# Kernel tuning notes

Measured on AMD Instinct MI355X. Metric: run time of the kernel, lower is better.

## Reference

```python
"""Hybrid bidirectional encoder block (Hymba-style parallel head groups), applied to two request groups with shared weights.

Per layer (pre-RMSNorm, plain residual adds):
  h = h + 1/2 * SwiGLU_1(RMSNorm(h))                       (macaron first half-step)
  u = RMSNorm(h) @ W_in                                     (single combined projection, columns partitioned)
      -> [q (4 heads x 2 x 64) | k (4 x 2 x 64) | v (4 x 128)] for differential attention
      -> [512 channels] for the multi-scale pooling mixer (4 groups of 128, windows 2/4/8/16)
  h = h + concat(diff_attn_out, pool_out) @ W_out           (single output projection)
  h = h + 1/2 * SwiGLU_2(RMSNorm(h))                       (macaron second half-step)
Final RMSNorm. 16 learned meta tokens are prepended before the first layer and dropped at the end.
T5 bucketed relative-position bias (32 buckets/head, one table shared by all layers) is added to both
softmax maps of the differential attention.

Inputs:  x_prompt (BATCH, SEQ, D_MODEL), x_sample (DEC_BATCH, DEC_SEQ, D_MODEL), weights.
Outputs: (y_prompt (BATCH, SEQ, D_MODEL), y_sample (DEC_BATCH, DEC_SEQ, D_MODEL)).
"""
import math
import jax, jax.numpy as jnp
from jax import lax

D_MODEL = 1024
BATCH = 16
SEQ = 2048
DEPTH = 1
DEC_BATCH = 8
DEC_SEQ = 8192

N_META = 16
ATTN_WIDTH = D_MODEL // 2
POOL_WIDTH = D_MODEL // 2
MIX_WIDTH = ATTN_WIDTH + POOL_WIDTH
N_ATTN_HEADS = 4
ATTN_DV = ATTN_WIDTH // N_ATTN_HEADS
ATTN_DQK = ATTN_DV // 2
QK_COLS = N_ATTN_HEADS * 2 * ATTN_DQK
POOL_WINDOWS = (2, 4, 8, 16)
N_POOL_GROUPS = len(POOL_WINDOWS)
POOL_GROUP = POOL_WIDTH // N_POOL_GROUPS
IN_COLS = 2 * QK_COLS + ATTN_WIDTH + POOL_WIDTH
D_FF = 2816
N_BUCKETS = 32
MAX_DISTANCE = 128
Q_BLOCK = 128
EPS = 1e-6


def _rmsnorm(x, g):
    xf = x.astype(jnp.float32)
    y = xf * lax.rsqrt(jnp.mean(xf * xf, axis=-1, keepdims=True) + EPS)
    return (y * g.astype(jnp.float32)).astype(x.dtype)


def _swiglu(x, w_gate, w_up, w_down):
    return (jax.nn.silu(x @ w_gate) * (x @ w_up)) @ w_down


def _rel_bucket(rel):
    half = N_BUCKETS // 2
    max_exact = half // 2
    ret = jnp.where(rel > 0, half, 0)
    n = jnp.abs(rel)
    nf = jnp.maximum(n, 1).astype(jnp.float32)
    large = max_exact + (jnp.log(nf / max_exact) / math.log(MAX_DISTANCE / max_exact)
                         * (half - max_exact)).astype(jnp.int32)
    large = jnp.minimum(large, half - 1)
    return ret + jnp.where(n < max_exact, n, large)


def _diff_attention(q, k, v, lam, bias_table):
    B, L = q.shape[0], q.shape[1]
    nb = -(-L // Q_BLOCK)
    Lp = nb * Q_BLOCK
    qp = jnp.pad(q, ((0, 0), (0, Lp - L), (0, 0), (0, 0), (0, 0)))
    qb = qp.reshape(B, nb, Q_BLOCK, N_ATTN_HEADS, 2, ATTN_DQK).transpose(1, 0, 2, 3, 4, 5)
    qpos = jnp.arange(Lp, dtype=jnp.int32).reshape(nb, Q_BLOCK)
    kpos = jnp.arange(L, dtype=jnp.int32)
    scale = ATTN_DQK ** -0.5

    def block(args):
        q_blk, pos = args
        bucket = _rel_bucket(kpos[None, :] - pos[:, None])
        bias = jnp.take(bias_table, bucket, axis=0).astype(jnp.float32)
        bias = bias.transpose(2, 0, 1)
        logits = jnp.einsum('bqhcd,bkhcd->bhcqk', q_blk, k).astype(jnp.float32) * scale
        logits = logits + bias[None, :, None]
        p = jax.nn.softmax(logits, axis=-1)
        a = p[:, :, 0] - lam * p[:, :, 1]
        return jnp.einsum('bhqk,bkhd->bqhd', a.astype(v.dtype), v)

    o = lax.map(block, (qb, qpos))
    o = o.transpose(1, 0, 2, 3, 4).reshape(B, Lp, N_ATTN_HEADS, ATTN_DV)
    return o[:, :L]


def _pool_mixer(u, pool_w, pool_scale):
    B, L = u.shape[0], u.shape[1]
    ug = u.reshape(B, L, N_POOL_GROUPS, POOL_GROUP)
    pos = jnp.arange(L, dtype=jnp.int32)
    outs = []
    for g, w in enumerate(POOL_WINDOWS):
        xg = ug[:, :, g].astype(jnp.float32)
        cs = jnp.concatenate([jnp.zeros((B, 1, POOL_GROUP), jnp.float32),
                              jnp.cumsum(xg, axis=1)], axis=1)
        lo = jnp.clip(pos - w // 2, 0, L)
        hi = jnp.clip(pos + w // 2, 0, L)
        cnt = (hi - lo).astype(jnp.float32)[None, :, None]
        mean = (jnp.take(cs, hi, axis=1) - jnp.take(cs, lo, axis=1)) / cnt
        outs.append((mean - xg).astype(u.dtype))
    pooled = jnp.stack(outs, axis=2)
    mixed = jnp.einsum('blgc,gcd->blgd', pooled, pool_w)
    return mixed.reshape(B, L, POOL_WIDTH) * pool_scale


def _encode(x, meta_tokens, rel_bias_table,
            norm_ffn1, ffn1_w_gate, ffn1_w_up, ffn1_w_down,
            norm_mix, w_in, lambda_q1, lambda_k1, lambda_q2, lambda_k2, subln_gain,
            pool_w, pool_scale, w_out,
            norm_ffn2, ffn2_w_gate, ffn2_w_up, ffn2_w_down, norm_final):
    B = x.shape[0]
    meta = jnp.broadcast_to(meta_tokens[None].astype(x.dtype), (B, N_META, D_MODEL))
    h = jnp.concatenate([meta, x], axis=1)
    L = h.shape[1]
    for l in range(DEPTH):
        lambda_init = 0.8 - 0.6 * math.exp(-0.3 * l)
        h = h + 0.5 * _swiglu(_rmsnorm(h, norm_ffn1[l]), ffn1_w_gate[l], ffn1_w_up[l], ffn1_w_down[l])
        u = _rmsnorm(h, norm_mix[l]) @ w_in[l]
        q = u[..., :QK_COLS].reshape(B, L, N_ATTN_HEADS, 2, ATTN_DQK)
        k = u[..., QK_COLS:2 * QK_COLS].reshape(B, L, N_ATTN_HEADS, 2, ATTN_DQK)
        v = u[..., 2 * QK_COLS:2 * QK_COLS + ATTN_WIDTH].reshape(B, L, N_ATTN_HEADS, ATTN_DV)
        p_in = u[..., 2 * QK_COLS + ATTN_WIDTH:]
        lam = (jnp.exp(jnp.sum(lambda_q1[l].astype(jnp.float32) * lambda_k1[l].astype(jnp.float32)))
               - jnp.exp(jnp.sum(lambda_q2[l].astype(jnp.float32) * lambda_k2[l].astype(jnp.float32)))
               + lambda_init)
        o = _diff_attention(q, k, v, lam, rel_bias_table)
        o = _rmsnorm(o, subln_gain[l]) * (1.0 - lambda_init)
        attn_out = o.reshape(B, L, ATTN_WIDTH)
        pool_out = _pool_mixer(p_in, pool_w[l], pool_scale[l])
        h = h + jnp.concatenate([attn_out, pool_out], axis=-1) @ w_out[l]
        h = h + 0.5 * _swiglu(_rmsnorm(h, norm_ffn2[l]), ffn2_w_gate[l], ffn2_w_up[l], ffn2_w_down[l])
    h = _rmsnorm(h, norm_final)
    return h[:, N_META:]


def setup_inputs(seed: int = 0) -> dict:
    key = jax.random.key(seed)
    ks = jax.random.split(key, 32)
    f32 = jnp.float32

    def nrm(k, shape, scale):
        return jax.random.normal(k, shape, f32) * scale

    def gain(k, shape):
        return 1.0 + 0.02 * jax.random.normal(k, shape, f32)

    return {
        "x_prompt": nrm(ks[0], (BATCH, SEQ, D_MODEL), 1.0),
        "x_sample": nrm(ks[1], (DEC_BATCH, DEC_SEQ, D_MODEL), 1.0),
        "meta_tokens": nrm(ks[2], (N_META, D_MODEL), 1.0),
        "rel_bias_table": nrm(ks[3], (N_BUCKETS, N_ATTN_HEADS), 0.5),
        "norm_ffn1": gain(ks[4], (DEPTH, D_MODEL)),
        "ffn1_w_gate": nrm(ks[5], (DEPTH, D_MODEL, D_FF), D_MODEL ** -0.5),
        "ffn1_w_up": nrm(ks[6], (DEPTH, D_MODEL, D_FF), D_MODEL ** -0.5),
        "ffn1_w_down": nrm(ks[7], (DEPTH, D_FF, D_MODEL), D_FF ** -0.5),
        "norm_mix": gain(ks[8], (DEPTH, D_MODEL)),
        "w_in": nrm(ks[9], (DEPTH, D_MODEL, IN_COLS), D_MODEL ** -0.5),
        "lambda_q1": nrm(ks[10], (DEPTH, ATTN_DQK), 0.1),
        "lambda_k1": nrm(ks[11], (DEPTH, ATTN_DQK), 0.1),
        "lambda_q2": nrm(ks[12], (DEPTH, ATTN_DQK), 0.1),
        "lambda_k2": nrm(ks[13], (DEPTH, ATTN_DQK), 0.1),
        "subln_gain": gain(ks[14], (DEPTH, ATTN_DV)),
        "pool_w": nrm(ks[15], (DEPTH, N_POOL_GROUPS, POOL_GROUP, POOL_GROUP), POOL_GROUP ** -0.5),
        "pool_scale": 1.0 + 0.1 * jax.random.normal(ks[16], (DEPTH, POOL_WIDTH), f32),
        "w_out": nrm(ks[17], (DEPTH, MIX_WIDTH, D_MODEL), MIX_WIDTH ** -0.5),
        "norm_ffn2": gain(ks[18], (DEPTH, D_MODEL)),
        "ffn2_w_gate": nrm(ks[19], (DEPTH, D_MODEL, D_FF), D_MODEL ** -0.5),
        "ffn2_w_up": nrm(ks[20], (DEPTH, D_MODEL, D_FF), D_MODEL ** -0.5),
        "ffn2_w_down": nrm(ks[21], (DEPTH, D_FF, D_MODEL), D_FF ** -0.5),
        "norm_final": gain(ks[22], (D_MODEL,)),
    }


def reference(x_prompt, x_sample, meta_tokens, rel_bias_table,
              norm_ffn1, ffn1_w_gate, ffn1_w_up, ffn1_w_down,
              norm_mix, w_in, lambda_q1, lambda_k1, lambda_q2, lambda_k2, subln_gain,
              pool_w, pool_scale, w_out,
              norm_ffn2, ffn2_w_gate, ffn2_w_up, ffn2_w_down, norm_final):
    y_prompt = _encode(x_prompt, meta_tokens, rel_bias_table,
                       norm_ffn1, ffn1_w_gate, ffn1_w_up, ffn1_w_down,
                       norm_mix, w_in, lambda_q1, lambda_k1, lambda_q2, lambda_k2, subln_gain,
                       pool_w, pool_scale, w_out,
                       norm_ffn2, ffn2_w_gate, ffn2_w_up, ffn2_w_down, norm_final)
    y_sample = _encode(x_sample, meta_tokens, rel_bias_table,
                       norm_ffn1, ffn1_w_gate, ffn1_w_up, ffn1_w_down,
                       norm_mix, w_in, lambda_q1, lambda_k1, lambda_q2, lambda_k2, subln_gain,
                       pool_w, pool_scale, w_out,
                       norm_ffn2, ffn2_w_gate, ffn2_w_up, ffn2_w_down, norm_final)
    return (y_prompt, y_sample)
```

## Files before the change

### kernel.hip

```cpp
#include <hip/hip_runtime.h>
#include <hip/hip_cooperative_groups.h>
#include <cstdio>
#include <cstdint>
namespace cg = cooperative_groups;

#ifndef MK_MULTI
#define MK_MULTI 0
#endif

#define LAS __attribute__((address_space(3)))
typedef unsigned short bf16_t;
typedef short bf16x8 __attribute__((ext_vector_type(8)));
typedef float f32x4 __attribute__((ext_vector_type(4)));
typedef float f32x16 __attribute__((ext_vector_type(16)));
typedef unsigned u32x4 __attribute__((ext_vector_type(4)));
typedef unsigned u32x2 __attribute__((ext_vector_type(2)));

constexpr int D = 1024, FF = 2816, NMETA = 16;
constexpr int NB1 = 16, S1 = 2048, NB2 = 8, S2 = 8192;
constexpr int L1 = S1 + NMETA, L2 = S2 + NMETA;
constexpr int M1 = NB1 * L1, M2 = NB2 * L2;
constexpr int MTOK = M1 + M2;
constexpr int MPAD = 98816;
constexpr int NOUT_ROWS = NB1 * S1 + NB2 * S2;
constexpr int NREAL = NOUT_ROWS, META0 = NREAL;
constexpr float EPS = 1e-6f;
constexpr float LOG2E = 1.4426950408889634f;
constexpr float C2 = 0.125f * LOG2E;
constexpr float SSQ_SCALE = 1048576.0f;

constexpr size_t MiB = 1u << 20;
constexpr size_t WS_CTL = 0;
constexpr size_t WS_BAR = 512 * 1024;
constexpr size_t WS_SSQ = 1 * MiB;
constexpr size_t WS_WGU1 = 8 * MiB, WS_WD1 = 20 * MiB, WS_WIN = 26 * MiB, WS_WOUT = 30 * MiB, WS_WGU2 = 32 * MiB, WS_WD2 = 44 * MiB;
constexpr size_t WS_H = 50 * MiB;
constexpr size_t WS_BIG = 243 * MiB;
constexpr size_t WS_U3 = WS_BIG;
constexpr size_t WS_VT = WS_BIG + (size_t)MPAD * 1536 * 2;
constexpr size_t WS_MIX = WS_VT + (size_t)512 * MPAD * 2;
constexpr size_t WS_H8 = WS_MIX + (size_t)MPAD * 1024 * 2;
constexpr size_t WS_WGU1_8 = WS_H8 + (size_t)MPAD * 1024, WS_WGU2_8 = WS_WGU1_8 + (size_t)2 * FF * D;
constexpr size_t WS_WD1_8 = WS_WGU2_8 + (size_t)2 * FF * D, WS_WD2_8 = WS_WD1_8 + (size_t)D * FF;
constexpr size_t WS_END = WS_WD2_8 + (size_t)D * FF;
constexpr size_t WS_HFFM = 128 * 1024;
constexpr float W8_SCALE = 64.0f, HFF8_SCALE = 8.0f, WD8_SCALE = 128.0f;
static_assert(WS_H + (size_t)MPAD * 2048 <= WS_BIG && WS_BIG + (size_t)MPAD * FF * 2 <= WS_H8, "ws map");
static_assert(WS_END <= 1024 * MiB, "ws map exceeds 1 GiB");

__device__ __forceinline__ unsigned cvt_pk_bf16(float lo, float hi) { unsigned r; asm volatile("v_cvt_pk_bf16_f32 %0, %1, %2" : "=v"(r) : "v"(lo), "v"(hi)); return r; }
typedef int i32x4 __attribute__((ext_vector_type(4)));
typedef int i32x8 __attribute__((ext_vector_type(8)));
__device__ __forceinline__ float clamp8(float v) { return __builtin_fminf(__builtin_fmaxf(v, -448.0f), 448.0f); }
__device__ __forceinline__ unsigned pk4_fp8(float a, float b, float c, float d) { int w = 0; w = __builtin_amdgcn_cvt_pk_fp8_f32(clamp8(a), clamp8(b), w, false); w = __builtin_amdgcn_cvt_pk_fp8_f32(clamp8(c), clamp8(d), w, true); return (unsigned)w; }
__device__ __forceinline__ float bf_lo(unsigned u) { return __uint_as_float(u << 16); }
__device__ __forceinline__ float bf_hi(unsigned u) { return __uint_as_float(u & 0xffff0000u); }
__device__ __forceinline__ float rstd_of(const unsigned long long* ssq, int row) { return rsqrtf((float)ssq[row] * (1.0f / (SSQ_SCALE * 1024.0f)) + EPS); }
__device__ __forceinline__ float wave_sum(float v) {
#pragma unroll
    for (int o = 1; o < 64; o <<= 1) v += __shfl_xor(v, o);
    return v;
}

namespace pg8 {
constexpr int BM = 256, BK = 64, HALF = 128, HTB = HALF * BK * 2, STAGE_BYTES = 8 * HTB, NXCD = 8, WGM = 8;
__host__ __device__ __forceinline__ int lds_byte(int r, int c) { const int st = (r >> 4) * 2 + (c >> 5), rr = r & 15, cc = c & 31, ob = rr * 64 + cc * 2; return st * 1024 + (ob ^ (((ob >> 9) & 1) << 5)); }
__host__ __device__ __forceinline__ void stage_rc(int b, int& R, int& C) { const int st = b / 1024, sb = b % 1024, swz = sb ^ (((sb >> 9) & 1) << 5); R = (st >> 1) * 16 + swz / 64; C = (st & 1) * 32 + (swz % 64) / 2; }
__host__ __device__ __forceinline__ int perm32(int rho) { const int n = rho >> 4, i = rho & 15; return 8 * (i >> 2) + 4 * n + (i & 3); }

struct Unit { int pm, pn; };
template <bool F8> struct FragSel { typedef bf16x8 type; };
template <> struct FragSel<true> { typedef i32x8 type; };
struct Gemm { const bf16_t* A; const bf16_t* Bt; int M, N, K; };

struct StaticOrder {
    int nM, nN, nwg, G, c;
    __host__ __device__ void init(int M, int N, int G_, int c_) { nM = M / BM; nN = N / BM; nwg = nM * nN; G = G_; c = c_; }
    __host__ __device__ bool next(int i, Unit& u) const {
        const long L = (long)i * G + c; if (L >= nwg) return false;
        int wgid = (int)L; { const int q = nwg / NXCD, r = nwg % NXCD, xcd = wgid % NXCD, off = wgid / NXCD; wgid = (xcd < r ? xcd * (q + 1) : r * (q + 1) + (xcd - r) * q) + off; }
        const int nig = WGM * nN, gid = wgid / nig, fm = gid * WGM, gsz = (nM - fm) < WGM ? (nM - fm) : WGM;
        u.pm = fm + ((wgid % nig) % gsz); u.pn = (wgid % nig) / gsz; return true;
    }
};

template <class Epi, class Sched, bool F8 = false>
__device__ __forceinline__ void gemm_phase(LAS unsigned char* lds, const Gemm g, const Sched& S, const Epi& E) {
    int tid = threadIdx.x; asm volatile("" : "+v"(tid));
    const int wid = __builtin_amdgcn_readfirstlane(tid >> 6), lane = tid & 63, wr = wid >> 2, wc = wid & 3, fr = lane & 15, fq = lane >> 4;
    using FragT = typename FragSel<F8>::type; constexpr int NKF = F8 ? 1 : 2;
    unsigned sc1 = 0x7F7F7F7Fu; asm volatile("" : "+v"(sc1));
    const int K = g.K, nt = K / BK;
    unsigned voffA[2], voffB[2];
#pragma unroll
    for (int i = 0; i < 2; ++i) { int R, C; stage_rc(tid * 16 + i * 8192, R, C); const int Rb = (R & ~31) + perm32(R & 31);
        voffA[i] = (unsigned)(R * K + C) * 2u; voffB[i] = (unsigned)(Rb * K + C) * 2u; }
    asm volatile("" : "+v"(voffA[0]), "+v"(voffA[1]), "+v"(voffB[0]), "+v"(voffB[1]));
    const size_t kstep = (size_t)(BK * 2);
    const size_t hstep = (size_t)HALF * K * 2;
    const size_t tstep = 2 * hstep;
    const unsigned ldsw = (unsigned)wid * 1024u;
    const int aoff = lds_byte(wr * 64 + fr, fq * 8), boff = lds_byte(wc * 32 + fr, fq * 8);
#define PG8_SA(b, h) (((b) * 2 + (h)) * HTB)
#define PG8_SB(b, h) ((4 + (b) * 2 + (h)) * HTB)
#define PG8_STAGE(bufoff, gbase, voff) do { _Pragma("unroll") for (int _i = 0; _i < 2; ++_i) \
        __builtin_amdgcn_global_load_lds((const unsigned*)((const char*)(gbase) + (voff)[_i]), (LAS unsigned*)(lds + (bufoff) + ldsw + _i * 8192), 16, 0, 0); } while (0)
#define PG8_LD1(dst, addr) do { if constexpr (F8) { dst[0] = __builtin_shufflevector(*(const LAS i32x4*)(addr), *(const LAS i32x4*)((addr) + 1024), 0, 1, 2, 3, 4, 5, 6, 7); } \
        else { _Pragma("unroll") for (int k = 0; k < NKF; ++k) dst[k] = *(const LAS FragT*)((addr) + k * 1024); } } while (0)
#define PG8_LDA(dst, b, h) do { _Pragma("unroll") for (int m = 0; m < 4; ++m) PG8_LD1(dst[m], lds + PG8_SA(b, h) + aoff + m * 2048); } while (0)
#define PG8_LDB(dst, b, h) do { _Pragma("unroll") for (int n = 0; n < 2; ++n) PG8_LD1(dst[n], lds + PG8_SB(b, h) + boff + n * 2048); } while (0)
#define PG8_MMA(ai, bj, At, Bt) do { __builtin_amdgcn_s_setprio(1); _Pragma("unroll") for (int m = 0; m < 4; ++m) _Pragma("unroll") for (int n = 0; n < 2; ++n) { \
        if constexpr (F8) { asm volatile("v_mfma_scale_f32_16x16x128_f8f6f4 %0, %1, %2, %0, %3, %3 op_sel_hi:[0,0,0]" : "+v"(acc[ai][bj][m][n]) : "v"(Bt[n][0]), "v"(At[m][0]), "v"(sc1)); } \
        else { _Pragma("unroll") for (int k = 0; k < 2; ++k) acc[ai][bj][m][n] = __builtin_amdgcn_mfma_f32_16x16x32_bf16(Bt[n][k], At[m][k], acc[ai][bj][m][n], 0, 0, 0); } } \
        __builtin_amdgcn_s_setprio(0); } while (0)
#define PG8_WAIT_V(n) asm volatile("s_waitcnt vmcnt(" #n ")" ::: "memory")
#define PG8_WAIT_L(n) asm volatile("s_waitcnt lgkmcnt(" #n ")" ::: "memory")
#define PG8_BAR __builtin_amdgcn_s_barrier()
#define PG8_SCHED __builtin_amdgcn_sched_barrier(0)
    Unit cur, nxt; int ui = 0;
    if (!S.next(0, cur)) return;
    f32x4 acc[2][2][4][2];
#pragma unroll
    for (int a = 0; a < 2; ++a)
#pragma unroll
        for (int b = 0; b < 2; ++b)
#pragma unroll
            for (int m = 0; m < 4; ++m)
// ... 38 lines not shown
                for (int m = 0; m < 4; ++m)
#pragma unroll
                    for (int n = 0; n < 2; ++n) acc[a][b][m][n] = (f32x4){0.f, 0.f, 0.f, 0.f};
        cur = nxt; cA = nA; cB = nB; ++ui;
        if (wr == 1) PG8_BAR;
    }
    PG8_WAIT_V(0);
    PG8_BAR;
#undef PG8_SA
#undef PG8_SB
#undef PG8_STAGE
#undef PG8_LDA
#undef PG8_LD1
#undef PG8_LDB
#undef PG8_MMA
#undef PG8_WAIT_V
#undef PG8_WAIT_L
#undef PG8_BAR
#undef PG8_SCHED
}

__device__ __forceinline__ float silu_mul(float g, float u) { return g * __builtin_amdgcn_rcpf(1.0f + __builtin_amdgcn_exp2f(-g * LOG2E)) * u; }
struct EpiGateUp {
    static constexpr bool PREF = true;
    unsigned char* O; const unsigned long long* ssq; float wsc;
    __device__ __forceinline__ void prefetch(unsigned long long (&pf)[8], const Unit& u, int wr, int fr) const {
        const int row0 = u.pm * BM + wr * 64 + fr;
#pragma unroll
        for (int ai = 0; ai < 2; ++ai)
#pragma unroll
            for (int m = 0; m < 4; ++m) pf[ai * 4 + m] = ssq[row0 + ai * HALF + m * 16];
    }
    __device__ __forceinline__ void operator()(const f32x4 (&acc)[2][2][4][2], const Unit& u, int wr, int wc, int fr, int fq, const unsigned long long (&pf)[8]) const {
        const int row0 = u.pm * BM + wr * 64 + fr, col0 = u.pn * HALF + wc * 32 + 8 * fq;
#pragma unroll
        for (int ai = 0; ai < 2; ++ai)
#pragma unroll
            for (int m = 0; m < 4; ++m) { const int row = row0 + ai * HALF + m * 16; const float rs = rsqrtf((float)pf[ai * 4 + m] * (1.0f / (SSQ_SCALE * 1024.0f)) + EPS) * wsc;
                const f32x4 g0 = acc[ai][0][m][0] * rs, g1 = acc[ai][0][m][1] * rs, u0 = acc[ai][1][m][0] * rs, u1 = acc[ai][1][m][1] * rs;
                u32x2 w; w.x = pk4_fp8(silu_mul(g0[0], u0[0]) * HFF8_SCALE, silu_mul(g0[1], u0[1]) * HFF8_SCALE, silu_mul(g0[2], u0[2]) * HFF8_SCALE, silu_mul(g0[3], u0[3]) * HFF8_SCALE);
                w.y = pk4_fp8(silu_mul(g1[0], u1[0]) * HFF8_SCALE, silu_mul(g1[1], u1[1]) * HFF8_SCALE, silu_mul(g1[2], u1[2]) * HFF8_SCALE, silu_mul(g1[3], u1[3]) * HFF8_SCALE);
                *(u32x2*)(O + (size_t)row * FF + col0) = w; }
    }
};
struct EpiResid {
    static constexpr bool PREF = false;
    bf16_t* H; unsigned long long* ssq_out; unsigned char* H8; float asc;
    __device__ __forceinline__ void operator()(const f32x4 (&acc)[2][2][4][2], const Unit& u, int wr, int wc, int fr, int fq) const {
        const int row0 = u.pm * BM + wr * 64 + fr, col0 = u.pn * BM + wc * 32 + 8 * fq;
#pragma unroll
        for (int ai = 0; ai < 2; ++ai)
#pragma unroll
            for (int m = 0; m < 4; ++m) { const int row = row0 + ai * HALF + m * 16; float ss = 0.f;
#pragma unroll
                for (int bj = 0; bj < 2; ++bj) { bf16_t* p = H + (size_t)row * D + col0 + bj * HALF; const u32x4 hv = *(const u32x4*)p;
                    const f32x4 a0 = acc[ai][bj][m][0] * asc, a1 = acc[ai][bj][m][1] * asc;
                    const float v0 = bf_lo(hv.x) + a0[0], v1 = bf_hi(hv.x) + a0[1], v2 = bf_lo(hv.y) + a0[2], v3 = bf_hi(hv.y) + a0[3];
                    const float v4 = bf_lo(hv.z) + a1[0], v5 = bf_hi(hv.z) + a1[1], v6 = bf_lo(hv.w) + a1[2], v7 = bf_hi(hv.w) + a1[3];
                    ss += (v0 * v0 + v1 * v1) + (v2 * v2 + v3 * v3) + (v4 * v4 + v5 * v5) + (v6 * v6 + v7 * v7);
                    u32x4 w; w.x = cvt_pk_bf16(v0, v1); w.y = cvt_pk_bf16(v2, v3); w.z = cvt_pk_bf16(v4, v5); w.w = cvt_pk_bf16(v6, v7);
                    *(u32x4*)p = w;
                    if (H8) { u32x2 w8; w8.x = pk4_fp8(v0, v1, v2, v3); w8.y = pk4_fp8(v4, v5, v6, v7); *(u32x2*)(H8 + (size_t)row * D + col0 + bj * HALF) = w8; } }
                ss += __shfl_xor(ss, 16); ss += __shfl_xor(ss, 32);
                if (fq == 0) atomicAdd(ssq_out + row, (unsigned long long)(ss * SSQ_SCALE + 0.5f)); }
    }
};
struct EpiRowScale {
    static constexpr bool PREF = false;
    bf16_t* O; int ldc; const unsigned long long* ssq;
    __device__ __forceinline__ void operator()(const f32x4 (&acc)[2][2][4][2], const Unit& u, int wr, int wc, int fr, int fq) const {
        const int row0 = u.pm * BM + wr * 64 + fr, col0 = u.pn * BM + wc * 32 + 8 * fq;
#pragma unroll
        for (int ai = 0; ai < 2; ++ai)
#pragma unroll
            for (int m = 0; m < 4; ++m) { const int row = row0 + ai * HALF + m * 16; const float rs = rstd_of(ssq, row);
#pragma unroll
                for (int bj = 0; bj < 2; ++bj) { const f32x4 v0 = acc[ai][bj][m][0] * rs, v1 = acc[ai][bj][m][1] * rs;
                    u32x4 w; w.x = cvt_pk_bf16(v0[0], v0[1]); w.y = cvt_pk_bf16(v0[2], v0[3]); w.z = cvt_pk_bf16(v1[0], v1[1]); w.w = cvt_pk_bf16(v1[2], v1[3]);
                    *(u32x4*)(O + (size_t)row * ldc + col0 + bj * HALF) = w; } }
    }
};
struct EpiColScale {
    static constexpr bool PREF = false;
    bf16_t* O; int ldc; const unsigned long long* ssq;
    __device__ __forceinline__ void operator()(const f32x4 (&acc)[2][2][4][2], const Unit& u, int wr, int wc, int fr, int fq) const {
        const int row0 = u.pm * BM + wr * 64 + fr, col0 = u.pn * BM + wc * 32 + 8 * fq;
#pragma unroll
        for (int bj = 0; bj < 2; ++bj) {
            float rs[8];
#pragma unroll
            for (int j = 0; j < 8; ++j) rs[j] = rstd_of(ssq, col0 + bj * HALF + j);
#pragma unroll
            for (int ai = 0; ai < 2; ++ai)
#pragma unroll
                for (int m = 0; m < 4; ++m) { const int row = row0 + ai * HALF + m * 16; const f32x4 v0 = acc[ai][bj][m][0], v1 = acc[ai][bj][m][1];
                    u32x4 w; w.x = cvt_pk_bf16(v0[0] * rs[0], v0[1] * rs[1]); w.y = cvt_pk_bf16(v0[2] * rs[2], v0[3] * rs[3]);
                    w.z = cvt_pk_bf16(v1[0] * rs[4], v1[1] * rs[5]); w.w = cvt_pk_bf16(v1[2] * rs[6], v1[3] * rs[7]);
                    *(u32x4*)(O + (size_t)row * ldc + col0 + bj * HALF) = w; }
        }
    }
};
}

template <int MODE>
__device__ __forceinline__ void tr2_item(const float* __restrict__ W, int ldw, int k0, int n0, bf16_t* __restrict__ WT, unsigned char* __restrict__ WT8, int ldt, int dst_row0, int dst_k0,
                                         const float* __restrict__ ks, float cs, float cs8, LAS float* scr, int lane) {
    f32x4 v[16];
#pragma unroll
    for (int i = 0; i < 16; ++i) { const int r = 2 * i + (lane >> 5); v[i] = *(const f32x4*)(W + (size_t)(k0 + r) * ldw + n0 + (lane & 31) * 4); }
#pragma unroll
    for (int i = 0; i < 16; ++i) { const int r = 2 * i + (lane >> 5); const float sc = ks ? ks[k0 + r] : 1.0f; LAS float* d = scr + r * 129 + (lane & 31) * 4;
        d[0] = v[i].x * sc; d[1] = v[i].y * sc; d[2] = v[i].z * sc; d[3] = v[i].w * sc; }
    asm volatile("s_waitcnt lgkmcnt(0)" ::: "memory");
    if constexpr (MODE != 0) { const int c = lane & 1;
#pragma unroll
        for (int j = 0; j < 4; ++j) { const int n = (lane >> 1) + 32 * j; const LAS float* s = scr + (16 * c) * 129 + n;
            u32x4 o; o.x = pk4_fp8(s[0 * 129] * cs8, s[1 * 129] * cs8, s[2 * 129] * cs8, s[3 * 129] * cs8); o.y = pk4_fp8(s[4 * 129] * cs8, s[5 * 129] * cs8, s[6 * 129] * cs8, s[7 * 129] * cs8);
            o.z = pk4_fp8(s[8 * 129] * cs8, s[9 * 129] * cs8, s[10 * 129] * cs8, s[11 * 129] * cs8); o.w = pk4_fp8(s[12 * 129] * cs8, s[13 * 129] * cs8, s[14 * 129] * cs8, s[15 * 129] * cs8);
            *(u32x4*)(WT8 + (size_t)(dst_row0 + n) * ldt + dst_k0 + k0 + 16 * c) = o; }
    }
    if constexpr (MODE != 1) { const int c = lane & 3;
#pragma unroll
        for (int j = 0; j < 8; ++j) { const int n = (lane >> 2) + 16 * j; const LAS float* s = scr + (8 * c) * 129 + n;
            u32x4 o; o.x = cvt_pk_bf16(s[0 * 129] * cs, s[1 * 129] * cs); o.y = cvt_pk_bf16(s[2 * 129] * cs, s[3 * 129] * cs); o.z = cvt_pk_bf16(s[4 * 129] * cs, s[5 * 129] * cs); o.w = cvt_pk_bf16(s[6 * 129] * cs, s[7 * 129] * cs);
            *(u32x4*)(WT + (size_t)(dst_row0 + n) * ldt + dst_k0 + k0 + 8 * c) = o; }
    }
    asm volatile("s_waitcnt lgkmcnt(0)" ::: "memory");
}

struct Args { const float* in[23]; float* out; unsigned char* ws; int ph_lo, ph_hi; };

__device__ __forceinline__ void prologue(const Args& a, LAS unsigned char* lds, int gw, int NGW, int lane, int wave) {
    asm volatile("" : "+v"(lane));
    unsigned char* ws = a.ws;
    LAS float* scr = (LAS float*)(lds + wave * 16512);
    bf16_t* WGU1 = (bf16_t*)(ws + WS_WGU1); bf16_t* WD1 = (bf16_t*)(ws + WS_WD1); bf16_t* WIN = (bf16_t*)(ws + WS_WIN); bf16_t* WOUT = (bf16_t*)(ws + WS_WOUT);
    constexpr int I_GU = (D / 32) * (FF / 128), I_DN = (FF / 32) * (D / 128), I_IN = (D / 32) * (2048 / 128), I_OUT = (512 / 32) * (D / 128);
    constexpr int NITEMS = 6 * I_GU + I_IN + I_OUT;
    static_assert(I_GU == I_DN, "item counts");
#ifdef PROBE_DUP_W
    for (int rep_ = 0; rep_ < 2; ++rep_)
#endif
    for (int it = gw; it < NITEMS; it += NGW) {
        int r = it;
        if (r < 6 * I_GU) {
            const int which = r / I_GU; r -= which * I_GU; const int layer = which / 3, kind = which % 3;
            if (kind < 2) { const int nblk = FF / 128, kb = r / nblk, nb = r % nblk, n0 = nb * 128; const int drow = nb * 256 + kind * 128;
                if (layer) tr2_item<1>(a.in[19 + kind], FF, kb * 32, n0, nullptr, ws + WS_WGU2_8, D, drow, 0, a.in[18], 1.0f, W8_SCALE, scr, lane);
                else tr2_item<2>(a.in[5 + kind], FF, kb * 32, n0, WGU1, ws + WS_WGU1_8, D, drow, 0, a.in[4], 1.0f, W8_SCALE, scr, lane);
            } else { const int nblk = D / 128, kb = r / nblk, nb = r % nblk, n0 = nb * 128;
                if (layer) tr2_item<1>(a.in[21], D, kb * 32, n0, nullptr, ws + WS_WD2_8, FF, n0, 0, nullptr, 0.5f, 0.5f * WD8_SCALE, scr, lane);
                else tr2_item<2>(a.in[7], D, kb * 32, n0, WD1, ws + WS_WD1_8, FF, n0, 0, nullptr, 0.5f, 0.5f * WD8_SCALE, scr, lane); }
            continue;
        }
        r -= 6 * I_GU;
        if (r < I_IN) { const int nblk = 2048 / 128, kb = r / nblk, nb = r % nblk, n0 = nb * 128;
            const int drow = n0 < 1024 ? n0 : (n0 < 1536 ? n0 + 512 : n0 - 512);
            tr2_item<0>(a.in[9], 2048, kb * 32, n0, WIN, nullptr, D, drow, 0, a.in[8], n0 < 512 ? C2 : 1.0f, 0.f, scr, lane); continue; }
        r -= I_IN;
        { const int nblk = D / 128, kb = r / nblk, nb = r % nblk, n0 = nb * 128;
          tr2_item<0>(a.in[17], D, kb * 32, n0, WOUT, nullptr, D, n0, 0, nullptr, 1.0f, 0.f, scr, lane); }
    }
    for (int it = gw; it < 2048; it += NGW) {
        const int g = it >> 9, nb = (it >> 5) & 15, cb = it & 31, n = nb * 64 + lane;
        const float* pw = a.in[15] + (size_t)(g * 128 + cb * 4) * 128; const float* ps = a.in[16] + g * 128; const float* wo = a.in[17] + (size_t)(512 + g * 128) * D + n;
        float acc[4] = {0.f, 0.f, 0.f, 0.f};
#pragma unroll 32
        for (int d = 0; d < 128; ++d) { const float w = wo[(size_t)d * D] * ps[d];
#pragma unroll
            for (int c = 0; c < 4; ++c) acc[c] += pw[c * 128 + d] * w; }
        u32x2 o0; o0.x = cvt_pk_bf16(acc[0], acc[1]); o0.y = cvt_pk_bf16(acc[2], acc[3]);
        *(u32x2*)(WOUT + (size_t)n * D + 512 + g * 128 + cb * 4) = o0;
    }
    bf16_t* H = (bf16_t*)(ws + WS_H); unsigned long long* SSQ = (unsigned long long*)(ws + WS_SSQ);
    for (int row0 = gw * 4; row0 < MPAD; row0 += NGW * 4) {
        f32x4 v[4][4];
#pragma unroll
        for (int i = 0; i < 4; ++i) { const int row = row0 + i;
            if (row < NREAL + NMETA) { const float* src = row < NB1 * S1 ? a.in[0] + (size_t)row * D : (row < NREAL ? a.in[1] + (size_t)(row - NB1 * S1) * D : a.in[2] + (size_t)(row - NREAL) * D);
#pragma unroll
                for (int j = 0; j < 4; ++j) v[i][j] = ((const f32x4*)src)[lane + 64 * j];
            } else {
#pragma unroll
                for (int j = 0; j < 4; ++j) v[i][j] = (f32x4){0.f, 0.f, 0.f, 0.f};
            } }
#pragma unroll
        for (int i = 0; i < 4; ++i) { const int row = row0 + i; float s = 0.f;
#pragma unroll
            for (int j = 0; j < 4; ++j) s += (v[i][j].x * v[i][j].x + v[i][j].y * v[i][j].y) + (v[i][j].z * v[i][j].z + v[i][j].w * v[i][j].w);
            s = wave_sum(s);
            u32x2* o8 = (u32x2*)(H + (size_t)row * D) + lane;
#pragma unroll
            for (int j = 0; j < 4; ++j) { u32x2 w; w.x = cvt_pk_bf16(v[i][j].x, v[i][j].y); w.y = cvt_pk_bf16(v[i][j].z, v[i][j].w); o8[64 * j] = w;
                ((unsigned*)(ws + WS_H8 + (size_t)row * D))[lane + 64 * j] = pk4_fp8(v[i][j].x, v[i][j].y, v[i][j].z, v[i][j].w); }
            if (lane == 0) { SSQ[row] = (unsigned long long)(s * SSQ_SCALE + 0.5f); SSQ[131072 + row] = 0ull; SSQ[2 * 131072 + row] = 0ull; SSQ[3 * 131072 + row] = 0ull; } }
    }
    if (gw == 0 && lane < 16) ((unsigned*)(ws + WS_CTL))[lane * 64] = 0u;
    if (blockIdx.x == 0) { for (int i = threadIdx.x; i < 257; i += 512) ((unsigned*)(ws + WS_BAR))[64 * i] = 0u; }
    {
        static_assert((size_t)NREAL * FF <= (size_t)(META0 + NMETA) * 1536 * 2, "hff (fp8, real rows only) must end below the zeroed U3 rows");
        bf16_t* U3z = (bf16_t*)(ws + WS_U3) + (size_t)(META0 + NMETA) * 1536; bf16_t* VTz = (bf16_t*)(ws + WS_VT) + META0 + NMETA;
        const u32x4 z4 = (u32x4){0u, 0u, 0u, 0u};
        for (int i = gw * 64 + lane; i < 48 * 1536 / 8; i += NGW * 64) *(u32x4*)(U3z + (size_t)i * 8) = z4;
        for (int i = gw * 64 + lane; i < 512 * 6; i += NGW * 64) *(u32x4*)(VTz + (size_t)(i / 6) * MPAD + (i % 6) * 8) = z4;
    }
}

__device__ __forceinline__ void pool_acc(float (&sum)[8], const u32x4 x, float sgn) {
    sum[0] += sgn * bf_lo(x.x); sum[1] += sgn * bf_hi(x.x); sum[2] += sgn * bf_lo(x.y); sum[3] += sgn * bf_hi(x.y);
    sum[4] += sgn * bf_lo(x.z); sum[5] += sgn * bf_hi(x.z); sum[6] += sgn * bf_lo(x.w); sum[7] += sgn * bf_hi(x.w); }
__device__ __forceinline__ void pool_phase(const bf16_t* __restrict__ U3, bf16_t* __restrict__ MIX, int gw, int NGW, int lane) {
    asm volatile("" : "+v"(lane));
    constexpr int NTASK = NREAL / 8;
    const int g = lane >> 4, w2 = 1 << g, col = lane * 8;
    const u32x4 z4 = (u32x4){0u, 0u, 0u, 0u};
    const bf16_t* xcol = U3 + 1024 + col;
    for (int task = gw; task < NTASK; task += NGW) {
        const int r0 = task * 8; int seqbase, L;
        if (r0 < NB1 * S1) { seqbase = r0 & ~(S1 - 1); L = L1; } else { seqbase = NB1 * S1 + ((r0 - NB1 * S1) & ~(S2 - 1)); L = L2; }
        const int t0 = r0 - seqbase + NMETA;
#define XROW(tt) (xcol + (size_t)((tt) < NMETA ? META0 + (tt) : seqbase + (tt) - NMETA) * 1536)
        u32x4 wv[16];
#pragma unroll
        for (int j = 0; j < 16; ++j) { const int tt = t0 - 8 + j; wv[j] = (j >= 8 - w2 && j < 8 + w2 && tt >= 0 && tt < L) ? *(const u32x4*)XROW(tt) : z4; }
        float sum[8];
#pragma unroll
        for (int e = 0; e < 8; ++e) sum[e] = 0.f;
#pragma unroll
        for (int j = 0; j < 16; ++j) pool_acc(sum, wv[j], 1.0f);
        u32x4 xc[8], xa[8], xs[8];
#pragma unroll
        for (int i = 0; i < 8; ++i) { const int t = t0 + i; xc[i] = *(const u32x4*)XROW(t);
            xa[i] = (t + w2 < L) ? *(const u32x4*)XROW(t + w2) : z4; xs[i] = (t - w2 >= 0) ? *(const u32x4*)XROW(t - w2) : z4; }
#pragma unroll
        for (int i = 0; i < 8; ++i) { const int t = t0 + i; const int lo = max(t - w2, 0), hi = min(t + w2, L); const float inv = 1.0f / (float)(hi - lo);
            const u32x4 x = xc[i];
            u32x4 o; o.x = cvt_pk_bf16(sum[0] * inv - bf_lo(x.x), sum[1] * inv - bf_hi(x.x)); o.y = cvt_pk_bf16(sum[2] * inv - bf_lo(x.y), sum[3] * inv - bf_hi(x.y));
            o.z = cvt_pk_bf16(sum[4] * inv - bf_lo(x.z), sum[5] * inv - bf_hi(x.z)); o.w = cvt_pk_bf16(sum[6] * inv - bf_lo(x.w), sum[7] * inv - bf_hi(x.w));
            *(u32x4*)(MIX + (size_t)(r0 + i) * D + 512 + col) = o;
            pool_acc(sum, xa[i], 1.0f); pool_acc(sum, xs[i], -1.0f); }
    }
#undef XROW
}

namespace att {
constexpr int STAGE = 32768;
constexpr int LDS_COMB = 0;
constexpr int LDS_LUT = 131072;
constexpr int LDS_MISC = 131072 + 2048;
constexpr float NEG = -1.0e30f;
constexpr int UNITS_PER_Q = 4 * 64 + 8 * 16;

__device__ __forceinline__ unsigned cvtpk(float lo, float hi) { typedef float f2 __attribute__((ext_vector_type(2))); typedef __bf16 b2 __attribute__((ext_vector_type(2)));
    f2 v = {lo, hi}; b2 b = __builtin_convertvector(v, b2); return __builtin_bit_cast(unsigned, b); }

__device__ __forceinline__ void attn_unit(LAS unsigned char* lds, const bf16_t* __restrict__ U3, const bf16_t* __restrict__ VT, bf16_t* __restrict__ MIX,
                                          const float* __restrict__ tbl, const float* __restrict__ gain, float lam, int grp, int b, int h, int qb) {
    int tid = threadIdx.x; asm volatile("" : "+v"(tid));
    const int lane = tid & 63, r32 = lane & 31, hi = lane >> 5;
    const int w = __builtin_amdgcn_readfirstlane(tid >> 6), c = w >> 2;
    const int S = grp ? S2 : S1, rowbase = grp ? NB1 * S1 + b * S2 : b * S1, NT = (S >> 6) + 1;
    const int qw0 = NMETA + qb * 128 + (w & 3) * 32, q = qw0 + r32;
    LAS float* lut = (LAS float*)(lds + LDS_LUT);
    if (tid < 257) { const int rel = tid - 128, n = rel < 0 ? -rel : rel;
        int bk = n < 8 ? n : 8 + (n >= 12) + (n >= 16) + (n >= 23) + (n >= 32) + (n >= 46) + (n >= 64) + (n >= 91);
        if (rel > 0) bk += 16;
        lut[tid] = tbl[bk * 4 + h] * LOG2E; }
    bf16x8 qr[4];
    { const bf16_t* qp = U3 + (size_t)(rowbase + q - NMETA) * 1536 + h * 128 + c * 64 + hi * 8;
#pragma unroll
      for (int d0 = 0; d0 < 4; ++d0) qr[d0] = *(const bf16x8*)(qp + d0 * 16); }
    const bf16_t* kg[2]; const bf16_t* vg[2];
#pragma unroll
    for (int i = 0; i < 2; ++i) { const int row = 4 * (i * 8 + w) + (lane >> 4), kch = (lane & 15) ^ (row & 15);
        kg[i] = U3 + (size_t)row * 1536 + 512 + h * 128 + kch * 8;
        const int rp = row, p = (lane & 15) ^ (rp & 15), dv = 2 * rp + (p >> 3), ch = p & 7;
        vg[i] = VT + (size_t)(h * 128 + dv) * MPAD + ch * 8; }
#define ATT_DMA(T, SLOT) do { LAS unsigned char* sb_ = lds + (SLOT) * STAGE + w * 1024; const int tr_ = ((T) < NT - 1) ? rowbase + (T) * 64 : META0; \
        __builtin_amdgcn_global_load_lds((const unsigned*)(kg[0] + (size_t)tr_ * 1536), (LAS unsigned*)(sb_), 16, 0, 0); \
        __builtin_amdgcn_global_load_lds((const unsigned*)(kg[1] + (size_t)tr_ * 1536), (LAS unsigned*)(sb_ + 8192), 16, 0, 0); \
        __builtin_amdgcn_global_load_lds((const unsigned*)(vg[0] + tr_), (LAS unsigned*)(sb_ + 16384), 16, 0, 0); \
        __builtin_amdgcn_global_load_lds((const unsigned*)(vg[1] + tr_), (LAS unsigned*)(sb_ + 24576), 16, 0, 0); } while (0)
    const int pi = (r32 & 0x13) | ((r32 & 4) << 1) | ((r32 & 8) >> 1);
    unsigned koff[4], voff[4];
#pragma unroll
    for (int d0 = 0; d0 < 4; ++d0) koff[d0] = pi * 256 + (((c * 8 + d0 * 2 + hi) ^ (pi & 15)) << 4);
#pragma unroll
    for (int j = 0; j < 4; ++j) voff[j] = 16384 + (r32 >> 1) * 256 + (((((r32 & 1) << 3) + 2 * j + hi) ^ (r32 >> 1)) << 4);

    ATT_DMA(0, 0); ATT_DMA(1, 1);
    asm volatile("s_waitcnt vmcnt(4)" ::: "memory");
    asm volatile("s_waitcnt lgkmcnt(0)" ::: "memory"); __builtin_amdgcn_s_barrier(); asm volatile("" ::: "memory");
    const float bL = lut[0], bR = lut[256];
    f32x16 o[4];
#pragma unroll
    for (int d0 = 0; d0 < 4; ++d0)
#pragma unroll
        for (int r = 0; r < 16; ++r) o[d0][r] = 0.f;
    float mhat = 0.f, l = 0.f;
    bf16x8 pf[4];
#pragma unroll
    for (int j = 0; j < 4; ++j) pf[j] = (bf16x8){0, 0, 0, 0, 0, 0, 0, 0};
    int slot = 0, slotp = 0, slot2 = 2;
#define SBAR() __builtin_amdgcn_sched_barrier(0)
#define EXP2(P, R) do { P[R] = __builtin_amdgcn_exp2f(P[R]); P[(R) + 1] = __builtin_amdgcn_exp2f(P[(R) + 1]); ssum += P[R]; ssum += P[(R) + 1]; asm volatile("" : "+v"(P), "+v"(ssum)); } while (0)
#define CVT8(P, B, J) do { u32x4 x_; x_.x = cvtpk(P[B], P[(B) + 1]); x_.y = cvtpk(P[(B) + 2], P[(B) + 3]); x_.z = cvtpk(P[(B) + 4], P[(B) + 5]); x_.w = cvtpk(P[(B) + 6], P[(B) + 7]); pf[J] = __builtin_bit_cast(bf16x8, x_); asm volatile("" : "+v"(pf[J])); } while (0)
#define VRD(J) do { _Pragma("unroll") for (int d0_ = 0; d0_ < 4; ++d0_) vf[(J) & 1][d0_] = *(const LAS bf16x8*)(pbuf + voff[J] + d0_ * 4096); } while (0)
#define PVM(J, D0) do { __builtin_amdgcn_s_setprio(1); o[D0] = __builtin_amdgcn_mfma_f32_32x32x16_bf16(vf[(J) & 1][D0], pf[J], o[D0], 0, 0, 0); __builtin_amdgcn_s_setprio(0); } while (0)
#define ATT_SCORES() do { \
        const float ci_ = (slow ? 0.f : (farl ? bL : bR)) - mhat; \
        _Pragma("unroll") for (int r = 0; r < 16; ++r) { p0[r] = ci_; p1[r] = ci_; } \
        { bf16x8 ka[4], kb[4]; \
          _Pragma("unroll") for (int d0 = 0; d0 < 4; ++d0) { ka[d0] = *(const LAS bf16x8*)(buf + koff[d0]); kb[d0] = *(const LAS bf16x8*)(buf + koff[d0] + 8192); } \
          SBAR(); \
          __builtin_amdgcn_s_setprio(1); \
          _Pragma("unroll") for (int d0 = 0; d0 < 4; ++d0) { p0 = __builtin_amdgcn_mfma_f32_32x32x16_bf16(ka[d0], qr[d0], p0, 0, 0, 0); p1 = __builtin_amdgcn_mfma_f32_32x32x16_bf16(kb[d0], qr[d0], p1, 0, 0, 0); } \
          __builtin_amdgcn_s_setprio(0); } \
        if (slow) { \
            _Pragma("unroll") for (int r = 0; r < 16; ++r) { const int kv = k0 + (r & 7) + 8 * hi + 16 * (r >> 3); const int rel = kv - q; \
                p0[r] += lut[min(max(rel, -128), 128) + 128]; p1[r] += lut[min(max(rel + 32, -128), 128) + 128]; \
                if (mt) { if (kv >= NMETA) p0[r] = NEG; p1[r] = NEG; } } \
        } \
    } while (0)
// ... 133 lines not shown
    asm volatile("" : "+v"(lane));
    for (int cb = blk; cb < D / 16; cb += G) {
        const f32x4 acc = meta_block(HFF, FF, WD + (size_t)cb * 16 * FF, FF, lane);
#pragma unroll
        for (int r = 0; r < 4; ++r) { const int row = META0 + 4 * (lane >> 4) + r; bf16_t* hp = H + (size_t)row * D + cb * 16 + (lane & 15);
            const float v = __uint_as_float((unsigned)*hp << 16) + acc[r]; *hp = bf16_of(v);
            float ss = v * v; ss += __shfl_xor(ss, 1); ss += __shfl_xor(ss, 2); ss += __shfl_xor(ss, 4); ss += __shfl_xor(ss, 8);
            if ((lane & 15) == 0) atomicAdd(ssq_out + row, (unsigned long long)(ss * SSQ_SCALE + 0.5f)); } }
}
__device__ __forceinline__ void meta_win(const bf16_t* H, const bf16_t* WIN, bf16_t* U3, bf16_t* VT, const unsigned long long* ssq, int blk, int G, int lane) {
    asm volatile("" : "+v"(lane));
    for (int cb = blk; cb < 2048 / 16; cb += G) {
        const f32x4 acc = meta_block(H + (size_t)META0 * D, D, WIN + (size_t)cb * 16 * D, D, lane);
#pragma unroll
        for (int r = 0; r < 4; ++r) { const int row = META0 + 4 * (lane >> 4) + r, col = cb * 16 + (lane & 15); const bf16_t v = bf16_of(acc[r] * rstd_of(ssq, row));
            if (col < 1536) U3[(size_t)row * 1536 + col] = v; else VT[(size_t)(col - 1536) * MPAD + row] = v; } }
}

__device__ __forceinline__ void flag_barrier(unsigned* bar, unsigned k) {
    asm volatile("s_waitcnt vmcnt(0)" ::: "memory");
    __syncthreads();
    if (threadIdx.x < 64) {
        const unsigned lane = threadIdx.x, G = gridDim.x;
        if (lane == 0) {
            __builtin_amdgcn_fence(__ATOMIC_RELEASE, "agent");
            asm volatile("s_waitcnt vmcnt(0)" ::: "memory");
            __hip_atomic_store(bar + 64u * (1u + blockIdx.x), k, __ATOMIC_RELAXED, __HIP_MEMORY_SCOPE_AGENT);
        }
        if (blockIdx.x == 0) {
            unsigned sp = 0;
            for (;;) {
                bool ok = true;
                for (unsigned i = lane; i < G; i += 64) ok = ok && (__hip_atomic_load(bar + 64u * (1u + i), __ATOMIC_RELAXED, __HIP_MEMORY_SCOPE_AGENT) >= k);
                if (__all(ok)) break;
                __builtin_amdgcn_s_sleep(1);
                if (++sp > (1u << 18)) break;
            }
            if (lane == 0) __hip_atomic_store(bar, k, __ATOMIC_RELAXED, __HIP_MEMORY_SCOPE_AGENT);
        }
        if (lane == 0) {
            unsigned sp = 0;
            while (__hip_atomic_load(bar, __ATOMIC_RELAXED, __HIP_MEMORY_SCOPE_AGENT) < k) { __builtin_amdgcn_s_sleep(1); if (++sp > (1u << 20)) break; }
            __builtin_amdgcn_fence(__ATOMIC_ACQUIRE, "agent");
            asm volatile("s_waitcnt vmcnt(0)" ::: "memory");
        }
    }
    __syncthreads();
}

__global__ void __launch_bounds__(512, 2) mk_fwd(Args a) {
    extern __shared__ __attribute__((aligned(16))) unsigned char lds_raw[];
    LAS unsigned char* lds = (LAS unsigned char*)lds_raw;
    cg::grid_group grid = cg::this_grid();
    const int tid = threadIdx.x, lane = tid & 63, wave = __builtin_amdgcn_readfirstlane(tid >> 6);
    const int G = gridDim.x, gw = blockIdx.x * 8 + wave, NGW = G * 8;
    unsigned char* ws = a.ws;
    bf16_t* H = (bf16_t*)(ws + WS_H); unsigned char* HFF = ws + WS_BIG; bf16_t* HFFM = (bf16_t*)(ws + WS_HFFM); bf16_t* U3 = (bf16_t*)(ws + WS_U3); bf16_t* VT = (bf16_t*)(ws + WS_VT); bf16_t* MIX = (bf16_t*)(ws + WS_MIX);
    unsigned long long* SSQ0 = (unsigned long long*)(ws + WS_SSQ); unsigned long long* SSQ1 = SSQ0 + 131072; unsigned long long* SSQ2 = SSQ0 + 2 * 131072; unsigned long long* SSQ3 = SSQ0 + 3 * 131072;
    const int lo = a.ph_lo, hi = a.ph_hi;
#define IN(k) (lo <= (k) && (k) < hi)
#define SEAM(k) do { if (IN(k) && IN((k) + 1)) { if ((k) == 0) grid.sync(); else flag_barrier((unsigned*)(ws + WS_BAR), (unsigned)(k)); } } while (0)

    if (IN(0)) prologue(a, lds, gw, NGW, lane, wave);
#ifdef PROBE_DUP_MISC
    if (IN(0)) { __syncthreads(); prologue(a, lds, gw, NGW, lane, wave); }
#endif
    SEAM(0);
#pragma unroll 1
    for (int pass = 0; pass < 2; ++pass) {
        const int pu = pass ? 6 : 1, pd = pass ? 7 : 2;
        if (IN(pu)) {
            if (pass == 0 && wave == 0) meta_gateup(H, (const bf16_t*)(ws + WS_WGU1), HFFM, SSQ0, (int)blockIdx.x, G, lane);
            pg8::Gemm g{(const bf16_t*)(ws + WS_H8), (const bf16_t*)(ws + (pass ? WS_WGU2_8 : WS_WGU1_8)), NREAL, 2 * FF, D / 2}; pg8::StaticOrder S; S.init(NREAL, 2 * FF, G, (int)blockIdx.x);
            pg8::EpiGateUp E{HFF, pass ? SSQ2 : SSQ0, 1.0f / W8_SCALE};
            pg8::gemm_phase<pg8::EpiGateUp, pg8::StaticOrder, true>(lds, g, S, E);
#ifdef PROBE_DUP_GU
            if (pass == 0) pg8::gemm_phase<pg8::EpiGateUp, pg8::StaticOrder>(lds, g, S, E);
#endif
        }
        SEAM(pu);
        if (IN(pd)) {
            if (pass == 0 && wave == 0) meta_down(HFFM, (const bf16_t*)(ws + WS_WD1), H, SSQ1, (int)blockIdx.x, G, lane);
            pg8::Gemm g{(const bf16_t*)HFF, (const bf16_t*)(ws + (pass ? WS_WD2_8 : WS_WD1_8)), NREAL, D, FF / 2}; pg8::StaticOrder S; S.init(NREAL, D, G, (int)blockIdx.x);
            pg8::EpiResid E{H, pass ? SSQ3 : SSQ1, nullptr, 1.0f / (HFF8_SCALE * WD8_SCALE)};
            pg8::gemm_phase<pg8::EpiResid, pg8::StaticOrder, true>(lds, g, S, E);
        }
        SEAM(pd);
        if (pass == 0) {
            if (IN(3)) {
                if (wave == 0) meta_win(H, (const bf16_t*)(ws + WS_WIN), U3, VT, SSQ1, (int)blockIdx.x, G, lane);
                { pg8::Gemm g{H, (const bf16_t*)(ws + WS_WIN), NREAL, 1536, D}; pg8::StaticOrder S; S.init(NREAL, 1536, G, (int)blockIdx.x);
                  pg8::EpiRowScale E{U3, 1536, SSQ1};
                  pg8::gemm_phase<pg8::EpiRowScale, pg8::StaticOrder>(lds, g, S, E); }
                { pg8::Gemm g{(const bf16_t*)(ws + WS_WIN) + (size_t)1536 * D, H, 512, NREAL, D}; pg8::StaticOrder S; S.init(512, NREAL, G, (int)blockIdx.x);
                  pg8::EpiColScale E{VT, MPAD, SSQ1};
                  pg8::gemm_phase<pg8::EpiColScale, pg8::StaticOrder>(lds, g, S, E); }
            }
            SEAM(3);
            if (IN(4)) {
                pool_phase(U3, MIX, gw, NGW, lane);
#ifdef PROBE_DUP_MISC
                pool_phase(U3, MIX, gw, NGW, lane);
#endif
                int ll = lane; asm volatile("" : "+v"(ll));
                const float s1 = wave_sum(a.in[10][ll] * a.in[11][ll]), s2 = wave_sum(a.in[12][ll] * a.in[13][ll]);
                const float lam = __expf(s1) - __expf(s2) + 0.2f;
                att::attn_phase(lds, U3, VT, MIX, a.in[3], a.in[14], lam, (unsigned*)(ws + WS_CTL));
#ifdef PROBE_DUP_ATT
                att::attn_phase(lds, U3, VT, MIX, a.in[3], a.in[14], lam, (unsigned*)(ws + WS_CTL) + 8 * 64);
#endif
            }
            SEAM(4);
            if (IN(5)) {
                pg8::Gemm g{MIX, (const bf16_t*)(ws + WS_WOUT), NREAL, D, D}; pg8::StaticOrder S; S.init(NREAL, D, G, (int)blockIdx.x);
                pg8::EpiResid E{H, SSQ2, ws + WS_H8, 1.0f};
                pg8::gemm_phase<pg8::EpiResid, pg8::StaticOrder>(lds, g, S, E);
            }
            SEAM(5);
        }
    }
    if (IN(8)) {
        const float* gf = a.in[22];
        for (int orow0 = gw * 4; orow0 < NOUT_ROWS; orow0 += NGW * 4) {
            u32x4 hv[4][2]; float rs[4];
#pragma unroll
            for (int i = 0; i < 4; ++i) { const int row = orow0 + i;
                rs[i] = rstd_of(SSQ3, row);
#pragma unroll
                for (int j = 0; j < 2; ++j) hv[i][j] = *(const u32x4*)(H + (size_t)row * D + (j * 64 + lane) * 8); }
#pragma unroll
            for (int j = 0; j < 2; ++j) { const int col = (j * 64 + lane) * 8; const f32x4 g0 = *(const f32x4*)(gf + col), g1 = *(const f32x4*)(gf + col + 4);
#pragma unroll
                for (int i = 0; i < 4; ++i) { const u32x4 h4 = hv[i][j]; const float r = rs[i];
                    f32x4 o0, o1; o0.x = bf_lo(h4.x) * r * g0.x; o0.y = bf_hi(h4.x) * r * g0.y; o0.z = bf_lo(h4.y) * r * g0.z; o0.w = bf_hi(h4.y) * r * g0.w;
                    o1.x = bf_lo(h4.z) * r * g1.x; o1.y = bf_hi(h4.z) * r * g1.y; o1.z = bf_lo(h4.w) * r * g1.z; o1.w = bf_hi(h4.w) * r * g1.w;
                    float* op = a.out + (size_t)(orow0 + i) * D + col; *(f32x4*)op = o0; *(f32x4*)(op + 4) = o1; } }
        }
    }
#undef IN
#undef SEAM
}

constexpr int LDS_BYTES = 147456;
extern "C" void kernel_launch(void* const* d_in, const int* in_sizes, int n_in, void* d_out, int out_size, void* d_ws, size_t ws_size, hipStream_t stream) {
    static int grid = 0;
    if (grid == 0) {
        if (n_in != 23 || out_size != NOUT_ROWS * D || ws_size < WS_END) { fprintf(stderr, "kernel_launch: unexpected shapes (n_in %d, out %d, ws %zu < %zu)\n", n_in, out_size, ws_size, (size_t)WS_END); grid = -1; return; }
        int dev = 0, cus = 0, per_cu = 0;
        (void)hipGetDevice(&dev); (void)hipDeviceGetAttribute(&cus, hipDeviceAttributeMultiprocessorCount, dev);
        (void)hipFuncSetAttribute((const void*)mk_fwd, hipFuncAttributeMaxDynamicSharedMemorySize, LDS_BYTES);
        if (hipOccupancyMaxActiveBlocksPerMultiprocessor(&per_cu, (const void*)mk_fwd, 512, LDS_BYTES) != hipSuccess || per_cu < 1) per_cu = 1;
        (void)hipGetLastError();
        grid = cus * 1;
        if (grid <= 0) grid = 256;
    }
    if (grid < 0) return;
    Args a{};
    for (int i = 0; i < 23; ++i) a.in[i] = (const float*)d_in[i];
    a.out = (float*)d_out; a.ws = (unsigned char*)d_ws;
#if MK_MULTI
    for (int p = 0; p < 9; ++p) { a.ph_lo = p; a.ph_hi = p + 1; hipLaunchKernelGGL(mk_fwd, dim3(grid), dim3(512), LDS_BYTES, stream, a); }
#else
    a.ph_lo = 0; a.ph_hi = 9;
    void* args[] = {&a};
    hipError_t e = hipLaunchCooperativeKernel((const void*)mk_fwd, dim3(grid), dim3(512), args, LDS_BYTES, stream);
    if (e != hipSuccess) fprintf(stderr, "cooperative launch failed: %s (grid %d)\n", hipGetErrorString(e), grid);
#endif
}
```

Measured before the change: 5.099 ms.

## Compute V projection in FP8 and schedule pooling dynamically after attention

Quantizes the V columns of W_in to FP8, with a scale, into a new workspace buffer. The first down-projection epilogue now also writes the FP8 copy of h, and the transposed V GEMM reads that copy through the FP8 path at half the K depth. The pooling phase moves after attention and takes work in chunks of 16 tasks from an atomic counter instead of a static stride, so it can fill the load imbalance left by attention. This trades some V precision for less GEMM time and adds atomic contention plus a dependency on a new control slot in the workspace.

Result: no change. 5.058 ms, median of 2 (-0.8%).

```diff
diff --git a/kernel.hip b/kernel.hip
--- a/kernel.hip
+++ b/kernel.hip
@@ -42,7 +42,8 @@
 constexpr size_t WS_H8 = WS_MIX + (size_t)MPAD * 1024 * 2;
 constexpr size_t WS_WGU1_8 = WS_H8 + (size_t)MPAD * 1024, WS_WGU2_8 = WS_WGU1_8 + (size_t)2 * FF * D;
 constexpr size_t WS_WD1_8 = WS_WGU2_8 + (size_t)2 * FF * D, WS_WD2_8 = WS_WD1_8 + (size_t)D * FF;
-constexpr size_t WS_END = WS_WD2_8 + (size_t)D * FF;
+constexpr size_t WS_WV8 = WS_WD2_8 + (size_t)D * FF;
+constexpr size_t WS_END = WS_WV8 + (size_t)512 * D;
 constexpr size_t WS_HFFM = 128 * 1024;
 constexpr float W8_SCALE = 64.0f, HFF8_SCALE = 8.0f, WD8_SCALE = 128.0f;
 static_assert(WS_H + (size_t)MPAD * 2048 <= WS_BIG && WS_BIG + (size_t)MPAD * FF * 2 <= WS_H8, "ws map");
@@ -247,14 +248,14 @@
 };
 struct EpiColScale {
     static constexpr bool PREF = false;
-    bf16_t* O; int ldc; const unsigned long long* ssq;
+    bf16_t* O; int ldc; const unsigned long long* ssq; float wsc;
     __device__ __forceinline__ void operator()(const f32x4 (&acc)[2][2][4][2], const Unit& u, int wr, int wc, int fr, int fq) const {
         const int row0 = u.pm * BM + wr * 64 + fr, col0 = u.pn * BM + wc * 32 + 8 * fq;
 #pragma unroll
         for (int bj = 0; bj < 2; ++bj) {
             float rs[8];
 #pragma unroll
-            for (int j = 0; j < 8; ++j) rs[j] = rstd_of(ssq, col0 + bj * HALF + j);
+            for (int j = 0; j < 8; ++j) rs[j] = rstd_of(ssq, col0 + bj * HALF + j) * wsc;
 #pragma unroll
             for (int ai = 0; ai < 2; ++ai)
 #pragma unroll
@@ -321,7 +322,9 @@
         r -= 6 * I_GU;
         if (r < I_IN) { const int nblk = 2048 / 128, kb = r / nblk, nb = r % nblk, n0 = nb * 128;
             const int drow = n0 < 1024 ? n0 : (n0 < 1536 ? n0 + 512 : n0 - 512);
-            tr2_item<0>(a.in[9], 2048, kb * 32, n0, WIN, nullptr, D, drow, 0, a.in[8], n0 < 512 ? C2 : 1.0f, 0.f, scr, lane); continue; }
+            tr2_item<0>(a.in[9], 2048, kb * 32, n0, WIN, nullptr, D, drow, 0, a.in[8], n0 < 512 ? C2 : 1.0f, 0.f, scr, lane);
+            if (n0 >= 1024 && n0 < 1536) tr2_item<1>(a.in[9], 2048, kb * 32, n0, nullptr, ws + WS_WV8, D, n0 - 1024, 0, a.in[8], 1.0f, W8_SCALE, scr, lane);
+            continue; }
         r -= I_IN;
         { const int nblk = D / 128, kb = r / nblk, nb = r % nblk, n0 = nb * 128;
           tr2_item<0>(a.in[17], D, kb * 32, n0, WOUT, nullptr, D, n0, 0, nullptr, 1.0f, 0.f, scr, lane); }
@@ -374,13 +377,18 @@
 __device__ __forceinline__ void pool_acc(float (&sum)[8], const u32x4 x, float sgn) {
     sum[0] += sgn * bf_lo(x.x); sum[1] += sgn * bf_hi(x.x); sum[2] += sgn * bf_lo(x.y); sum[3] += sgn * bf_hi(x.y);
     sum[4] += sgn * bf_lo(x.z); sum[5] += sgn * bf_hi(x.z); sum[6] += sgn * bf_lo(x.w); sum[7] += sgn * bf_hi(x.w); }
-__device__ __forceinline__ void pool_phase(const bf16_t* __restrict__ U3, bf16_t* __restrict__ MIX, int gw, int NGW, int lane) {
+__device__ __forceinline__ void pool_phase(const bf16_t* __restrict__ U3, bf16_t* __restrict__ MIX, unsigned* ctr, int lane) {
     asm volatile("" : "+v"(lane));
     constexpr int NTASK = NREAL / 8;
+    static_assert(NTASK % 16 == 0, "pool task chunks");
     const int g = lane >> 4, w2 = 1 << g, col = lane * 8;
     const u32x4 z4 = (u32x4){0u, 0u, 0u, 0u};
     const bf16_t* xcol = U3 + 1024 + col;
-    for (int task = gw; task < NTASK; task += NGW) {
+    for (;;) {
+        int base = 0; if (lane == 0) base = (int)atomicAdd(ctr, 16u);
+        base = __builtin_amdgcn_readfirstlane(base);
+        if (base >= NTASK) break;
+    for (int task = base; task < base + 16; ++task) {
         const int r0 = task * 8; int seqbase, L;
         if (r0 < NB1 * S1) { seqbase = r0 & ~(S1 - 1); L = L1; } else { seqbase = NB1 * S1 + ((r0 - NB1 * S1) & ~(S2 - 1)); L = L2; }
         const int t0 = r0 - seqbase + NMETA;
@@ -404,6 +412,7 @@
             o.z = cvt_pk_bf16(sum[4] * inv - bf_lo(x.z), sum[5] * inv - bf_hi(x.z)); o.w = cvt_pk_bf16(sum[6] * inv - bf_lo(x.w), sum[7] * inv - bf_hi(x.w));
             *(u32x4*)(MIX + (size_t)(r0 + i) * D + 512 + col) = o;
             pool_acc(sum, xa[i], 1.0f); pool_acc(sum, xs[i], -1.0f); }
+    }
     }
 #undef XROW
 }
@@ -703,7 +712,7 @@
         if (IN(pd)) {
             if (pass == 0 && wave == 0) meta_down(HFFM, (const bf16_t*)(ws + WS_WD1), H, SSQ1, (int)blockIdx.x, G, lane);
             pg8::Gemm g{(const bf16_t*)HFF, (const bf16_t*)(ws + (pass ? WS_WD2_8 : WS_WD1_8)), NREAL, D, FF / 2}; pg8::StaticOrder S; S.init(NREAL, D, G, (int)blockIdx.x);
-            pg8::EpiResid E{H, pass ? SSQ3 : SSQ1, nullptr, 1.0f / (HFF8_SCALE * WD8_SCALE)};
+            pg8::EpiResid E{H, pass ? SSQ3 : SSQ1, pass ? nullptr : ws + WS_H8, 1.0f / (HFF8_SCALE * WD8_SCALE)};
             pg8::gemm_phase<pg8::EpiResid, pg8::StaticOrder, true>(lds, g, S, E);
         }
         SEAM(pd);
@@ -713,20 +722,17 @@
                 { pg8::Gemm g{H, (const bf16_t*)(ws + WS_WIN), NREAL, 1536, D}; pg8::StaticOrder S; S.init(NREAL, 1536, G, (int)blockIdx.x);
                   pg8::EpiRowScale E{U3, 1536, SSQ1};
                   pg8::gemm_phase<pg8::EpiRowScale, pg8::StaticOrder>(lds, g, S, E); }
-                { pg8::Gemm g{(const bf16_t*)(ws + WS_WIN) + (size_t)1536 * D, H, 512, NREAL, D}; pg8::StaticOrder S; S.init(512, NREAL, G, (int)blockIdx.x);
-                  pg8::EpiColScale E{VT, MPAD, SSQ1};
-                  pg8::gemm_phase<pg8::EpiColScale, pg8::StaticOrder>(lds, g, S, E); }
+                { pg8::Gemm g{(const bf16_t*)(ws + WS_WV8), (const bf16_t*)(ws + WS_H8), 512, NREAL, D / 2}; pg8::StaticOrder S; S.init(512, NREAL, G, (int)blockIdx.x);
+                  pg8::EpiColScale E{VT, MPAD, SSQ1, 1.0f / W8_SCALE};
+                  pg8::gemm_phase<pg8::EpiColScale, pg8::StaticOrder, true>(lds, g, S, E); }
             }
             SEAM(3);
             if (IN(4)) {
-                pool_phase(U3, MIX, gw, NGW, lane);
-#ifdef PROBE_DUP_MISC
-                pool_phase(U3, MIX, gw, NGW, lane);
-#endif
                 int ll = lane; asm volatile("" : "+v"(ll));
                 const float s1 = wave_sum(a.in[10][ll] * a.in[11][ll]), s2 = wave_sum(a.in[12][ll] * a.in[13][ll]);
                 const float lam = __expf(s1) - __expf(s2) + 0.2f;
                 att::attn_phase(lds, U3, VT, MIX, a.in[3], a.in[14], lam, (unsigned*)(ws + WS_CTL));
+                pool_phase(U3, MIX, (unsigned*)(ws + WS_CTL) + 15 * 64, ll);
 #ifdef PROBE_DUP_ATT
                 att::attn_phase(lds, U3, VT, MIX, a.in[3], a.in[14], lam, (unsigned*)(ws + WS_CTL) + 8 * 64);
 #endif
```
